# Kernel tuning notes

Measured on AMD Instinct MI355X. Metric: run time of the kernel, lower is better.

Reference implementation:

```python
"""Hybrid bidirectional encoder trunk (Griffin-style gated parallel merge).

One layer:
  h   = RMSNorm(x)
  z   = h @ W_in   (single combined input projection, columns partitioned into
        [pool channels | MLA q-latent | MLA kv-latent | MLA rope key | gate_pool | gate_mla])
  A   = multi-scale centred pooling mixer (4 channel groups, windows 2/4/8/16, mean - self,
        per-group linear map, per-channel scale)
  B   = multi-head latent attention (low-rank q and kv, decoupled rotary key, QK-norm),
        bidirectional, swept in 128-query blocks
  m   = sigmoid(g_pool) * (A @ P_pool) + sigmoid(g_mla) * (B @ P_mla)
  x   = x + m @ W_o
  x   = x + ConvGLU(RMSNorm(x))   (up-proj -> centred depthwise conv width 3 -> SiLU gate -> down-proj)

Inputs : x_prompt (BATCH, SEQ, D_MODEL), x_sample (DEC_BATCH, DEC_SEQ, D_MODEL), weights stacked
         over a leading DEPTH axis.
Outputs: (y_prompt (BATCH, SEQ, D_MODEL), y_sample (DEC_BATCH, DEC_SEQ, D_MODEL)).
"""
import math
import jax, jax.numpy as jnp
from jax import lax

D_MODEL = 4096
BATCH = 2
SEQ = 8192
DEPTH = 1
DEC_BATCH = 1
DEC_SEQ = 8192

RMS_EPS = 1e-6
POOL_WIDTH = D_MODEL // 2
POOL_WINDOWS = (2, 4, 8, 16)
N_POOL_GROUPS = len(POOL_WINDOWS)
POOL_GROUP = POOL_WIDTH // N_POOL_GROUPS
N_HEADS = 16
NOPE_DIM = 128
ROPE_DIM = 64
V_DIM = 128
QK_DIM = NOPE_DIM + ROPE_DIM
Q_LORA = D_MODEL // 4
KV_LORA = D_MODEL // 8
MLA_WIDTH = N_HEADS * V_DIM
ROPE_THETA = 10000.0
Q_BLOCK = 128
D_FF = 11008
CONV_W = 3
OFF_POOL = 0
OFF_CQ = OFF_POOL + POOL_WIDTH
OFF_CKV = OFF_CQ + Q_LORA
OFF_KR = OFF_CKV + KV_LORA
OFF_GP = OFF_KR + ROPE_DIM
OFF_GM = OFF_GP + D_MODEL
IN_COLS = OFF_GM + D_MODEL


def _rmsnorm(x, g):
    xf = x.astype(jnp.float32)
    y = xf * lax.rsqrt(jnp.mean(xf * xf, axis=-1, keepdims=True) + RMS_EPS)
    return (y * g.astype(jnp.float32)).astype(x.dtype)


def _rope_tables(S):
    inv = 1.0 / (ROPE_THETA ** (jnp.arange(0, ROPE_DIM, 2, dtype=jnp.float32) / ROPE_DIM))
    ang = jnp.arange(S, dtype=jnp.float32)[:, None] * inv[None, :]
    return jnp.cos(ang), jnp.sin(ang)


def _apply_rope(x, cos, sin):
    xf = x.astype(jnp.float32)
    x1, x2 = jnp.split(xf, 2, axis=-1)
    c = cos[None, :, None, :]
    s = sin[None, :, None, :]
    out = jnp.concatenate([x1 * c - x2 * s, x2 * c + x1 * s], axis=-1)
    return out.astype(x.dtype)


def _multiscale_pool(u):
    B, S, _ = u.shape
    ug = u.reshape(B, S, N_POOL_GROUPS, POOL_GROUP).astype(jnp.float32)
    cs = jnp.pad(jnp.cumsum(ug, axis=1), ((0, 0), (1, 0), (0, 0), (0, 0)))
    t = jnp.arange(S)
    means = []
    for gi, w in enumerate(POOL_WINDOWS):
        lo = jnp.clip(t - w // 2, 0, S)
        hi = jnp.clip(t + (w - w // 2), 0, S)
        csg = cs[:, :, gi]
        cnt = (hi - lo).astype(jnp.float32)[None, :, None]
        means.append((csg[:, hi] - csg[:, lo]) / cnt)
    mean = jnp.stack(means, axis=2)
    return (mean - ug).astype(u.dtype)


def _attention(q, k, v):
    B, S, H, Dq = q.shape
    nblk = S // Q_BLOCK
    scale = 1.0 / math.sqrt(Dq)
    qb = q.reshape(B, nblk, Q_BLOCK, H, Dq).transpose(1, 0, 2, 3, 4)

    def one_block(qi):
        s = jnp.einsum('bqhd,bkhd->bhqk', qi, k, preferred_element_type=jnp.float32) * scale
        p = jax.nn.softmax(s, axis=-1)
        return jnp.einsum('bhqk,bkhd->bqhd', p.astype(v.dtype), v)

    o = lax.map(one_block, qb)
    return o.transpose(1, 0, 2, 3, 4).reshape(B, S, H * V_DIM)


def _dwconv3(a, w, b):
    ap = jnp.pad(a, ((0, 0), (1, 1), (0, 0)))
    return ap[:, :-2] * w[0] + ap[:, 1:-1] * w[1] + ap[:, 2:] * w[2] + b


def _layer(x, norm_mix_gain, w_in, pool_w, pool_scale, q_a_norm_gain, w_uq, kv_a_norm_gain,
           w_ukv, q_norm_gain, k_norm_gain, w_branch_pool, w_branch_mla, w_o, norm_ffn_gain,
           w_up, conv_w, conv_b, w_down):
    B, S, _ = x.shape
    h = _rmsnorm(x, norm_mix_gain)
    z = h @ w_in
    u_pool = z[..., OFF_POOL:OFF_CQ]
    c_q = z[..., OFF_CQ:OFF_CKV]
    c_kv = z[..., OFF_CKV:OFF_KR]
    k_rope = z[..., OFF_KR:OFF_GP]
    g_pool = z[..., OFF_GP:OFF_GM]
    g_mla = z[..., OFF_GM:IN_COLS]

    pooled = _multiscale_pool(u_pool)
    a_out = jnp.einsum('bsgc,gcd->bsgd', pooled, pool_w).reshape(B, S, POOL_WIDTH) * pool_scale

    q = (_rmsnorm(c_q, q_a_norm_gain) @ w_uq).reshape(B, S, N_HEADS, QK_DIM)
    kv = (_rmsnorm(c_kv, kv_a_norm_gain) @ w_ukv).reshape(B, S, N_HEADS, NOPE_DIM + V_DIM)
    k_nope, v = kv[..., :NOPE_DIM], kv[..., NOPE_DIM:]
    k_r = jnp.broadcast_to(k_rope[:, :, None, :], (B, S, N_HEADS, ROPE_DIM))
    k = jnp.concatenate([k_nope, k_r], axis=-1)
    q = _rmsnorm(q, q_norm_gain)
    k = _rmsnorm(k, k_norm_gain)
    cos, sin = _rope_tables(S)
    q = jnp.concatenate([q[..., :NOPE_DIM], _apply_rope(q[..., NOPE_DIM:], cos, sin)], axis=-1)
    k = jnp.concatenate([k[..., :NOPE_DIM], _apply_rope(k[..., NOPE_DIM:], cos, sin)], axis=-1)
    b_out = _attention(q, k, v)

    m = jax.nn.sigmoid(g_pool) * (a_out @ w_branch_pool) + jax.nn.sigmoid(g_mla) * (b_out @ w_branch_mla)
    x = x + m @ w_o

    h2 = _rmsnorm(x, norm_ffn_gain)
    up = _dwconv3(h2 @ w_up, conv_w, conv_b)
    gate, val = up[..., :D_FF], up[..., D_FF:]
    return x + (jax.nn.silu(gate) * val) @ w_down


def _trunk(x, norm_mix_gain, w_in, pool_w, pool_scale, q_a_norm_gain, w_uq, kv_a_norm_gain,
           w_ukv, q_norm_gain, k_norm_gain, w_branch_pool, w_branch_mla, w_o, norm_ffn_gain,
           w_up, conv_w, conv_b, w_down):
    for l in range(DEPTH):
        x = _layer(x, norm_mix_gain[l], w_in[l], pool_w[l], pool_scale[l], q_a_norm_gain[l],
                   w_uq[l], kv_a_norm_gain[l], w_ukv[l], q_norm_gain[l], k_norm_gain[l],
                   w_branch_pool[l], w_branch_mla[l], w_o[l], norm_ffn_gain[l], w_up[l],
                   conv_w[l], conv_b[l], w_down[l])
    return x


def setup_inputs(seed: int = 0) -> dict:
    key = jax.random.key(seed)
    ks = jax.random.split(key, 20)
    f32 = jnp.float32
    L = DEPTH

    def nrm(k, shape, fan_in):
        return jax.random.normal(k, shape, f32) * (fan_in ** -0.5)

    def gain(k, n):
        return 1.0 + 0.02 * jax.random.normal(k, (L, n), f32)

    return {
        "x_prompt": jax.random.normal(ks[0], (BATCH, SEQ, D_MODEL), f32),
        "x_sample": jax.random.normal(ks[1], (DEC_BATCH, DEC_SEQ, D_MODEL), f32),
        "norm_mix_gain": gain(ks[2], D_MODEL),
        "w_in": nrm(ks[3], (L, D_MODEL, IN_COLS), D_MODEL),
        "pool_w": nrm(ks[4], (L, N_POOL_GROUPS, POOL_GROUP, POOL_GROUP), POOL_GROUP),
        "pool_scale": 1.0 + 0.1 * jax.random.normal(ks[5], (L, POOL_WIDTH), f32),
        "q_a_norm_gain": gain(ks[6], Q_LORA),
        "w_uq": nrm(ks[7], (L, Q_LORA, N_HEADS * QK_DIM), Q_LORA),
        "kv_a_norm_gain": gain(ks[8], KV_LORA),
        "w_ukv": nrm(ks[9], (L, KV_LORA, N_HEADS * (NOPE_DIM + V_DIM)), KV_LORA),
        "q_norm_gain": gain(ks[10], QK_DIM),
        "k_norm_gain": gain(ks[11], QK_DIM),
        "w_branch_pool": nrm(ks[12], (L, POOL_WIDTH, D_MODEL), POOL_WIDTH),
        "w_branch_mla": nrm(ks[13], (L, MLA_WIDTH, D_MODEL), MLA_WIDTH),
        "w_o": nrm(ks[14], (L, D_MODEL, D_MODEL), D_MODEL),
        "norm_ffn_gain": gain(ks[15], D_MODEL),
        "w_up": nrm(ks[16], (L, D_MODEL, 2 * D_FF), D_MODEL),
        "conv_w": nrm(ks[17], (L, CONV_W, 2 * D_FF), CONV_W),
        "conv_b": 0.01 * jax.random.normal(ks[18], (L, 2 * D_FF), f32),
        "w_down": nrm(ks[19], (L, D_FF, D_MODEL), D_FF),
    }


def reference(x_prompt, x_sample, norm_mix_gain, w_in, pool_w, pool_scale, q_a_norm_gain, w_uq,
              kv_a_norm_gain, w_ukv, q_norm_gain, k_norm_gain, w_branch_pool, w_branch_mla, w_o,
              norm_ffn_gain, w_up, conv_w, conv_b, w_down):
    y_prompt = _trunk(x_prompt, norm_mix_gain, w_in, pool_w, pool_scale, q_a_norm_gain, w_uq,
                      kv_a_norm_gain, w_ukv, q_norm_gain, k_norm_gain, w_branch_pool,
                      w_branch_mla, w_o, norm_ffn_gain, w_up, conv_w, conv_b, w_down)
    y_sample = _trunk(x_sample, norm_mix_gain, w_in, pool_w, pool_scale, q_a_norm_gain, w_uq,
                      kv_a_norm_gain, w_ukv, q_norm_gain, k_norm_gain, w_branch_pool,
                      w_branch_mla, w_o, norm_ffn_gain, w_up, conv_w, conv_b, w_down)
    return (y_prompt, y_sample)
```

## Files before the change

### kernel.hip

```cpp
#include <hip/hip_runtime.h>
#include <cstdio>
#include <cstdint>
namespace pg8 {
#define PG8_LAS __attribute__((address_space(3)))
typedef unsigned short bf16_t;
typedef short bf16x8 __attribute__((ext_vector_type(8)));
typedef float f32x4 __attribute__((ext_vector_type(4)));
typedef unsigned u32x4 __attribute__((ext_vector_type(4)));
constexpr int BM = 256, BK = 64, HALF = 128, HTB = HALF * BK * 2  , STAGE_BYTES = 8 * HTB, NXCD = 8, WGM = 8;

__host__ __device__ __forceinline__ int lds_byte(int r, int c) { const int st = (r >> 4) * 2 + (c >> 5), rr = r & 15, cc = c & 31, ob = rr * 64 + cc * 2; return st * 1024 + (ob ^ (((ob >> 9) & 1) << 5)); }
__host__ __device__ __forceinline__ void stage_rc(int b, int& R, int& C) { const int st = b / 1024, sb = b % 1024, swz = sb ^ (((sb >> 9) & 1) << 5); R = (st >> 1) * 16 + swz / 64; C = (st & 1) * 32 + (swz % 64) / 2; }
__host__ __device__ __forceinline__ int perm32(int rho) { const int n = rho >> 4, i = rho & 15; return 8 * (i >> 2) + 4 * n + (i & 3); }

struct Unit { int pm, pn; };
struct Gemm { const bf16_t* A; const bf16_t* Bt; int M, N, K; };

struct StaticOrder {
    int nM, nN, nwg, G, c;
    __host__ __device__ void init(int M, int N, int G_, int c_) { nM = M / BM; nN = N / BM; nwg = nM * nN; G = G_; c = c_; }
    __host__ __device__ bool next(int i, Unit& u) const {
        const long L = (long)i * G + c; if (L >= nwg) return false;
        int wgid = (int)L; { const int q = nwg / NXCD, r = nwg % NXCD, xcd = wgid % NXCD, off = wgid / NXCD; wgid = (xcd < r ? xcd * (q + 1) : r * (q + 1) + (xcd - r) * q) + off; }
        const int nig = WGM * nN, gid = wgid / nig, fm = gid * WGM, gsz = (nM - fm) < WGM ? (nM - fm) : WGM;
// ... 53 lines not shown
#pragma unroll
                for (int bj = 0; bj < 2; ++bj) st8(rowp + bj * HALF, acc[ai][bj][m][0], acc[ai][bj][m][1]); }
    }
};
struct EpiPool {
    static constexpr bool PERM = true, AFTER_DRAIN = false;
    bf16_t* O; const float* scale;
    __device__ __forceinline__ void operator()(const f32x4 (&acc)[2][2][4][2], const Unit& u, int wr, int wc, int fr, int fq) const {
        const int g = u.pm / 96, row0 = (u.pm % 96) * BM + wr * 64 + fr, col0 = g * 512 + (u.pn & 1) * 256 + wc * 32 + 8 * fq;
        f32x4 sv[2][2];
#pragma unroll
        for (int bj = 0; bj < 2; ++bj)
#pragma unroll
            for (int n = 0; n < 2; ++n) sv[bj][n] = *(const f32x4*)(scale + col0 + bj * HALF + 4 * n);
#pragma unroll
        for (int ai = 0; ai < 2; ++ai)
#pragma unroll
            for (int m = 0; m < 4; ++m) { bf16_t* rowp = O + (size_t)(row0 + ai * HALF + m * 16) * 2048 + col0;
#pragma unroll
                for (int bj = 0; bj < 2; ++bj) st8(rowp + bj * HALF, acc[ai][bj][m][0] * sv[bj][0], acc[ai][bj][m][1] * sv[bj][1]); }
    }
};
struct EpiGateA {
    static constexpr bool PERM = true, AFTER_DRAIN = false;
    bf16_t* T; const bf16_t* ZG;
    __device__ __forceinline__ void operator()(const f32x4 (&acc)[2][2][4][2], const Unit& u, int wr, int wc, int fr, int fq) const {
        const int row0 = u.pm * BM + wr * 64 + fr, col0 = u.pn * BM + wc * 32 + 8 * fq;
#pragma unroll
        for (int ai = 0; ai < 2; ++ai)
#pragma unroll
            for (int m = 0; m < 4; ++m) { const size_t r = (size_t)(row0 + ai * HALF + m * 16);
#pragma unroll
                for (int bj = 0; bj < 2; ++bj) { f32x4 g0, g1; ld8(ZG + r * 8192 + col0 + bj * HALF, g0, g1);
                    st8(T + r * 4096 + col0 + bj * HALF, acc[ai][bj][m][0] * sig4(g0), acc[ai][bj][m][1] * sig4(g1)); } }
    }
};
struct EpiGateB {
    static constexpr bool PERM = true, AFTER_DRAIN = false;
    const bf16_t* T; bf16_t* Mo; const bf16_t* ZG;
    __device__ __forceinline__ void operator()(const f32x4 (&acc)[2][2][4][2], const Unit& u, int wr, int wc, int fr, int fq) const {
        const int row0 = u.pm * BM + wr * 64 + fr, col0 = u.pn * BM + wc * 32 + 8 * fq;
#pragma unroll
        for (int ai = 0; ai < 2; ++ai)
#pragma unroll
            for (int m = 0; m < 4; ++m) { const size_t r = (size_t)(row0 + ai * HALF + m * 16);
#pragma unroll
                for (int bj = 0; bj < 2; ++bj) { f32x4 g0, g1, t0, t1; ld8(ZG + r * 8192 + 4096 + col0 + bj * HALF, g0, g1); ld8(T + r * 4096 + col0 + bj * HALF, t0, t1);
                    st8(Mo + r * 4096 + col0 + bj * HALF, t0 + acc[ai][bj][m][0] * sig4(g0), t1 + acc[ai][bj][m][1] * sig4(g1)); } }
    }
};
struct EpiResX {
    static constexpr bool PERM = false, AFTER_DRAIN = false;
    const float *xp, *xs; float* out;
    __device__ __forceinline__ void operator()(const f32x4 (&acc)[2][2][4][2], const Unit& u, int wr, int wc, int fr, int fq) const {
        const float* xb = (u.pm < 64) ? xp + (size_t)u.pm * BM * 4096 : xs + (size_t)(u.pm - 64) * BM * 4096;
        float* ob = out + (size_t)u.pm * BM * 4096;
        const int rl0 = wr * 64 + fr, col0 = u.pn * BM + wc * 32 + 4 * fq;
#pragma unroll
        for (int ai = 0; ai < 2; ++ai)
#pragma unroll
            for (int m = 0; m < 4; ++m) { const size_t off = (size_t)(rl0 + ai * HALF + m * 16) * 4096 + col0;
#pragma unroll
                for (int bj = 0; bj < 2; ++bj)
#pragma unroll
                    for (int n = 0; n < 2; ++n) { const f32x4 xv = *(const f32x4*)(xb + off + bj * HALF + n * 16); *(f32x4*)(ob + off + bj * HALF + n * 16) = xv + acc[ai][bj][m][n]; }
                asm volatile("" ::: "memory"); }
    }
};
struct EpiResOut {
    static constexpr bool PERM = false, AFTER_DRAIN = false;
    float* out;
    __device__ __forceinline__ void operator()(const f32x4 (&acc)[2][2][4][2], const Unit& u, int wr, int wc, int fr, int fq) const {
        float* ob = out + (size_t)u.pm * BM * 4096;
        const int rl0 = wr * 64 + fr, col0 = u.pn * BM + wc * 32 + 4 * fq;
#pragma unroll
        for (int ai = 0; ai < 2; ++ai)
#pragma unroll
            for (int m = 0; m < 4; ++m) { const size_t off = (size_t)(rl0 + ai * HALF + m * 16) * 4096 + col0;
#pragma unroll
                for (int bj = 0; bj < 2; ++bj)
#pragma unroll
                    for (int n = 0; n < 2; ++n) { const f32x4 xv = *(const f32x4*)(ob + off + bj * HALF + n * 16); *(f32x4*)(ob + off + bj * HALF + n * 16) = xv + acc[ai][bj][m][n]; }
                asm volatile("" ::: "memory"); }
    }
};
template <class Epi, class Sched, bool ALIGN_EPI = false, bool SP2 = false>
__device__ __forceinline__ void gemm_phase(PG8_LAS unsigned char* lds, const Gemm g, const Sched& S, const Epi& E) {
    int tid_l = threadIdx.x; asm volatile("" : "+v"(tid_l));
    const int tid = tid_l, wid = __builtin_amdgcn_readfirstlane(tid >> 6), lane = tid & 63, wr = wid >> 2, wc = wid & 3, fr = lane & 15, fq = lane >> 4;
    const int K = g.K, nt = K / BK;
    unsigned voffA[2], voffB[2];
#pragma unroll
    for (int i = 0; i < 2; ++i) { int R, C; stage_rc(tid * 16 + i * 8192, R, C); const int Rb = Epi::PERM ? ((R & ~31) + perm32(R & 31)) : R;
        voffA[i] = (unsigned)(R * K + C) * 2u; voffB[i] = (unsigned)(Rb * K + C) * 2u; }
    const size_t kstep = (size_t)(BK * 2);
    const size_t hstep = (size_t)HALF * K * 2;
    const size_t tstep = 2 * hstep;
    const unsigned ldsw = (unsigned)wid * 1024u;
    const int aoff = lds_byte(wr * 64 + fr, fq * 8), boff = lds_byte(wc * 32 + fr, fq * 8);
#define PG8_SA(b, h) (((b) * 2 + (h)) * HTB)
#define PG8_SB(b, h) ((4 + (b) * 2 + (h)) * HTB)
#define PG8_STAGE(bufoff, gbase, voff) do { _Pragma("unroll") for (int _i = 0; _i < 2; ++_i) \
        __builtin_amdgcn_global_load_lds((const unsigned*)((const char*)(gbase) + (voff)[_i]), (PG8_LAS unsigned*)(lds + (bufoff) + ldsw + _i * 8192), 16, 0, 0); } while (0)
#define PG8_LDA(dst, b, h) do { _Pragma("unroll") for (int m = 0; m < 4; ++m) _Pragma("unroll") for (int k = 0; k < 2; ++k) dst[m][k] = *(const PG8_LAS bf16x8*)(lds + PG8_SA(b, h) + aoff + m * 2048 + k * 1024); } while (0)
#define PG8_LDB(dst, b, h) do { _Pragma("unroll") for (int n = 0; n < 2; ++n) _Pragma("unroll") for (int k = 0; k < 2; ++k) dst[n][k] = *(const PG8_LAS bf16x8*)(lds + PG8_SB(b, h) + boff + n * 2048 + k * 1024); } while (0)
#define PG8_MMA(ai, bj, At, Bt) do { __builtin_amdgcn_s_setprio(1); _Pragma("unroll") for (int m = 0; m < 4; ++m) _Pragma("unroll") for (int n = 0; n < 2; ++n) _Pragma("unroll") for (int k = 0; k < 2; ++k) \
        acc[ai][bj][m][n] = __builtin_amdgcn_mfma_f32_16x16x32_bf16(Bt[n][k], At[m][k], acc[ai][bj][m][n], 0, 0, 0); __builtin_amdgcn_s_setprio(0); } while (0)
#define PG8_WAIT_V(n) asm volatile("s_waitcnt vmcnt(" #n ")" ::: "memory")
#define PG8_WAIT_L(n) asm volatile("s_waitcnt lgkmcnt(" #n ")" ::: "memory")
#define PG8_BAR __builtin_amdgcn_s_barrier()
#define PG8_SCHED __builtin_amdgcn_sched_barrier(0)
    Unit cur, nxt; int ui = 0;
    if (!S.next(0, cur)) return;
    f32x4 acc[2][2][4][2];
#pragma unroll
    for (int a = 0; a < 2; ++a)
#pragma unroll
        for (int b = 0; b < 2; ++b)
#pragma unroll
            for (int m = 0; m < 4; ++m)
#pragma unroll
                for (int n = 0; n < 2; ++n) acc[a][b][m][n] = (f32x4){0.f, 0.f, 0.f, 0.f};
    bf16x8 At[4][2], B0[2][2], B1[2][2];
    const char* cA = (const char*)g.A + (size_t)cur.pm * tstep; const char* cB = (const char*)g.Bt + (size_t)cur.pn * tstep;
    S.a_ready(cur);
    if constexpr (SP2) {
        PG8_STAGE(PG8_SB(0, 0), cB, voffB); PG8_STAGE(PG8_SB(0, 1), cB + hstep, voffB); PG8_STAGE(PG8_SA(0, 0), cA, voffA); PG8_STAGE(PG8_SA(0, 1), cA + hstep, voffA);
        if (wr == 1) PG8_BAR;
        PG8_WAIT_V(2); PG8_BAR;
        PG8_STAGE(PG8_SB(1, 0), cB + kstep, voffB); PG8_STAGE(PG8_SA(1, 0), cA + kstep, voffA); PG8_STAGE(PG8_SB(1, 1), cB + hstep + kstep, voffB);
        PG8_WAIT_V(6); PG8_BAR;
    } else {
        PG8_STAGE(PG8_SB(0, 0), cB, voffB); PG8_STAGE(PG8_SA(0, 0), cA, voffA); PG8_STAGE(PG8_SB(0, 1), cB + hstep, voffB); PG8_STAGE(PG8_SA(0, 1), cA + hstep, voffA);
        if (wr == 1) PG8_BAR;
        PG8_WAIT_V(4); PG8_BAR;
        PG8_STAGE(PG8_SB(1, 0), cB + kstep, voffB); PG8_STAGE(PG8_SA(1, 0), cA + kstep, voffA); PG8_STAGE(PG8_SB(1, 1), cB + hstep + kstep, voffB);
        PG8_WAIT_V(6); PG8_BAR;
    }
    for (;;) {
        const bool has_next = S.next(ui + 1, nxt);
        const char* nA = has_next ? (const char*)g.A + (size_t)nxt.pm * tstep : cA; const char* nB = has_next ? (const char*)g.Bt + (size_t)nxt.pn * tstep : cB;
        for (int t = 0; t < nt; t += 2) {
            const bool last = (t == nt - 2);
            const char* a1 = cA + (size_t)(t + 1) * kstep;
            const char* a2 = last ? nA : cA + (size_t)(t + 2) * kstep; const char* b2 = last ? nB : cB + (size_t)(t + 2) * kstep;
            const char* a3 = a2 + kstep; const char* b3 = b2 + kstep;
            if (last && has_next) S.a_ready(nxt);
            if constexpr (SP2) {
            PG8_LDB(B0, 0, 0); PG8_LDB(B1, 0, 1); PG8_SCHED; PG8_LDA(At, 0, 0); PG8_STAGE(PG8_SA(1, 1), a1 + hstep, voffA);
            PG8_WAIT_V(8); PG8_WAIT_L(0); PG8_BAR; PG8_MMA(0, 0, At, B0); PG8_MMA(0, 1, At, B1); PG8_BAR; PG8_SCHED;
            PG8_LDA(At, 0, 1); PG8_STAGE(PG8_SB(0, 0), b2, voffB); PG8_STAGE(PG8_SB(0, 1), b2 + hstep, voffB); PG8_STAGE(PG8_SA(0, 0), a2, voffA);
            PG8_WAIT_V(8); PG8_WAIT_L(0); PG8_BAR; PG8_MMA(1, 0, At, B0); PG8_MMA(1, 1, At, B1); PG8_BAR; PG8_SCHED;
            PG8_LDB(B0, 1, 0); PG8_LDB(B1, 1, 1); PG8_SCHED; PG8_LDA(At, 1, 0); PG8_STAGE(PG8_SA(0, 1), a2 + hstep, voffA);
            PG8_WAIT_V(8); PG8_WAIT_L(0); PG8_BAR; PG8_MMA(0, 0, At, B0); PG8_MMA(0, 1, At, B1); PG8_BAR; PG8_SCHED;
            PG8_LDA(At, 1, 1); PG8_STAGE(PG8_SB(1, 0), b3, voffB); PG8_STAGE(PG8_SB(1, 1), b3 + hstep, voffB); PG8_STAGE(PG8_SA(1, 0), a3, voffA);
            PG8_WAIT_V(8); PG8_WAIT_L(0); PG8_BAR; PG8_MMA(1, 0, At, B0); PG8_MMA(1, 1, At, B1); PG8_BAR; PG8_SCHED;
            } else {
            PG8_LDB(B0, 0, 0); PG8_SCHED; PG8_LDA(At, 0, 0); PG8_STAGE(PG8_SA(1, 1), a1 + hstep, voffA);
            PG8_WAIT_L(8); PG8_BAR; PG8_WAIT_L(0); PG8_MMA(0, 0, At, B0); PG8_BAR; PG8_SCHED;
            PG8_LDB(B1, 0, 1); PG8_STAGE(PG8_SB(0, 0), b2, voffB);
            PG8_BAR; PG8_WAIT_L(0); PG8_MMA(0, 1, At, B1); PG8_BAR;
            PG8_LDA(At, 0, 1); PG8_STAGE(PG8_SA(0, 0), a2, voffA);
            PG8_BAR; PG8_WAIT_L(0); PG8_MMA(1, 0, At, B0); PG8_BAR; PG8_SCHED;
            PG8_STAGE(PG8_SB(0, 1), b2 + hstep, voffB);
            PG8_WAIT_V(6); PG8_BAR; PG8_MMA(1, 1, At, B1); PG8_BAR;
            PG8_LDB(B0, 1, 0); PG8_SCHED; PG8_LDA(At, 1, 0); PG8_STAGE(PG8_SA(0, 1), a2 + hstep, voffA);
// ... 110 lines not shown
  const s16x4 l0 = tr_read<v_rd_off(D0, 0, 0)>(vb), h0 = tr_read<v_rd_off(D0, 0, 1)>(vb), l1 = tr_read<v_rd_off(D0, 1, 0)>(vb), h1 = tr_read<v_rd_off(D0, 1, 1)>(vb);
  const s16x4 l2 = tr_read<v_rd_off(D0, 2, 0)>(vb), h2 = tr_read<v_rd_off(D0, 2, 1)>(vb), l3 = tr_read<v_rd_off(D0, 3, 0)>(vb), h3 = tr_read<v_rd_off(D0, 3, 1)>(vb);
  asm volatile("s_waitcnt lgkmcnt(0)" ::: "memory"); ATT_SBAR();
#define ATT_PK(L, H) (bf16x8){L[0], L[1], L[2], L[3], H[0], H[1], H[2], H[3]}
  od = __builtin_amdgcn_mfma_f32_32x32x16_bf16(pa0, ATT_PK(l0, h0), od, 0, 0, 0);
  od = __builtin_amdgcn_mfma_f32_32x32x16_bf16(pa1, ATT_PK(l1, h1), od, 0, 0, 0);
  od = __builtin_amdgcn_mfma_f32_32x32x16_bf16(pa2, ATT_PK(l2, h2), od, 0, 0, 0);
  od = __builtin_amdgcn_mfma_f32_32x32x16_bf16(pa3, ATT_PK(l3, h3), od, 0, 0, 0);
#undef ATT_PK
}
__device__ __forceinline__ void pv_d0(f32x16 (&o)[4], int vb, bf16x8 pa0, bf16x8 pa1, bf16x8 pa2, bf16x8 pa3) {
  pv_one<0>(o[0], vb, pa0, pa1, pa2, pa3); pv_one<1>(o[1], vb, pa0, pa1, pa2, pa3); pv_one<2>(o[2], vb, pa0, pa1, pa2, pa3); pv_one<3>(o[3], vb, pa0, pa1, pa2, pa3);
}

__device__ __forceinline__ void attn_unit(const bf16_t* __restrict__ Qb, const bf16_t* __restrict__ Kh, const bf16_t* __restrict__ Vh, bf16_t* __restrict__ Ob, ATT_LAS unsigned char* lds) {
  int tid_l = threadIdx.x; asm volatile("" : "+v"(tid_l));
  const int tid = tid_l, wid = tid >> 6, lane = tid & 63, r32 = lane & 31, hi = lane >> 5;
  ATT_LAS unsigned char* Kl = lds + OFF_K; ATT_LAS unsigned char* Vl = lds + OFF_V;
  ATT_LAS float* scr = (ATT_LAS float*)(lds + OFF_SCR) + wid * 64; ATT_LAS float* li_l = scr; ATT_LAS float* al_l = scr + 32;
  float m_reg = -1e30f, l_reg = 0.f; f32x16 o[4] = {}; bf16x8 qr[12];
  const bf16_t* Qw = Qb + (size_t)(wid * 32 + r32) * LDQ + hi * 8;
#pragma unroll
  for (int d0 = 0; d0 < 12; ++d0) qr[d0] = *(const bf16x8*)(Qw + d0 * 16);
  int kg[3], kl[3];
#pragma unroll
  for (int i = 0; i < 3; ++i) { const int idx = tid + 512 * i, row = idx / 24, c16 = idx % 24; kg[i] = row * LDK + c16 * 8; kl[i] = row * KROW + c16 * 16; }
  const int sr = tid >> 4, sc = (tid & 15) * 8;
  const int vg0 = sr * LDV + sc, vg1 = (32 + sr) * LDV + sc, vl0 = v_st(sr, sc), vl1 = v_st(32 + sr, sc);
  const int vb0 = (int)(unsigned)(uintptr_t)Vl + v_rd_base(lane);
  bf16x8 ks0, ks1, ks2, vs0, vs1;
#define ATT_SLOAD(key0) do { const bf16_t* kp = Kh + (size_t)(key0) * LDK; const bf16_t* vp = Vh + (size_t)(key0) * LDV; \
    ks0 = *(const bf16x8*)(kp + kg[0]); ks1 = *(const bf16x8*)(kp + kg[1]); ks2 = *(const bf16x8*)(kp + kg[2]); vs0 = *(const bf16x8*)(vp + vg0); vs1 = *(const bf16x8*)(vp + vg1); } while (0)
#define ATT_SWRITE(b) do { *(ATT_LAS bf16x8*)(Kl + (b) * SHM_K + kl[0]) = ks0; *(ATT_LAS bf16x8*)(Kl + (b) * SHM_K + kl[1]) = ks1; *(ATT_LAS bf16x8*)(Kl + (b) * SHM_K + kl[2]) = ks2; \
    *(ATT_LAS bf16x8*)(Vl + (b) * SHM_V + vl0) = vs0; *(ATT_LAS bf16x8*)(Vl + (b) * SHM_V + vl1) = vs1; } while (0)
  constexpr int NT = SEQ / 64;
  ATT_SLOAD(0); ATT_SWRITE(0); __syncthreads();
  for (int j = 0; j < NT; ++j) {
    const int b = j & 1;
    if (j + 1 < NT) ATT_SLOAD((j + 1) * 64);
    f32x16 p0, p1; float mn, al; bf16x8 pa0, pa1, pa2, pa3;
    qkt(p0, p1, Kl + b * SHM_K, qr, r32, hi);
    partialSM(p0, p1, m_reg, mn, al);
    if (__any(al < 1.f)) { if (hi == 0) al_l[r32] = al; asm volatile("s_waitcnt lgkmcnt(0)" ::: "memory");
#pragma unroll
      for (int d = 0; d < 4; ++d)
#pragma unroll
        for (int r = 0; r < 16; ++r) o[d][r] *= al_l[crow(r, hi)]; }
    finishSM(p0, p1, al, l_reg, pa0, pa1, pa2, pa3);
    pv_d0(o, vb0 + b * SHM_V, pa0, pa1, pa2, pa3);
    if (j + 1 < NT) ATT_SWRITE(b ^ 1);
    __syncthreads();
  }
  if (hi == 0) li_l[r32] = l_reg;
  asm volatile("s_waitcnt lgkmcnt(0)" ::: "memory");
  float rli[16];
#pragma unroll
  for (int r = 0; r < 16; ++r) rli[r] = __builtin_amdgcn_rcpf(li_l[crow(r, hi)]);
  bf16_t* Ow = Ob + (size_t)(wid * 32) * LDO;
#pragma unroll
  for (int r = 0; r < 16; ++r) { const int orow = crow(r, hi);
#pragma unroll
    for (int d0 = 0; d0 < 4; ++d0) { const float v = o[d0][r] * rli[r]; Ow[(size_t)orow * LDO + d0 * 32 + r32] = (bf16_t)(cvtpk(v, v) & 0xffffu); } }
#undef ATT_SLOAD
#undef ATT_SWRITE
}
}

constexpr int NWAVES = 8;
constexpr int M = 24576, DM = 4096, SEQ = 8192, NSEQ = 3, MP = 16384;
constexpr int DFF = 11008, NUP = 22016, NIN = 12032;
constexpr float RMS_EPS = 1e-6f;
constexpr size_t MiB = 1u << 20;
constexpr size_t WS_CTL = 0, CTL_ZERO_BYTES = 1 * MiB;
constexpr size_t WS_ROPE = 1 * MiB;
constexpr size_t WS_BPOOL = 4 * MiB, WS_BUQ = 6 * MiB, WS_BUKV = 12 * MiB, WS_BBP = 16 * MiB, WS_BBM = 32 * MiB, WS_BO = 48 * MiB, WS_BIN = 80 * MiB;
constexpr size_t WS_A = 176 * MiB;
constexpr size_t WS_B = 368 * MiB;
constexpr size_t WS_ZK = 536 * MiB;
constexpr size_t WS_ZG = 548 * MiB;
constexpr size_t WS_AO = 932 * MiB;
constexpr size_t WS_F = 1028 * MiB;
constexpr size_t WS_BOUT = 1220 * MiB;
constexpr size_t WS_END1 = 1316 * MiB;
constexpr size_t WS_BUP = 4 * MiB, WS_BDOWN = 176 * MiB, WS_H2 = 262 * MiB, WS_U = 454 * MiB, WS_ACT = 798 * MiB, WS_END2 = 970 * MiB;
constexpr size_t WS_NEED = WS_END1;
constexpr int CW_TMO = 0, CW_CODE = 1, CW_BAR = 4096;
constexpr int RING_OFF = 0, RING_BYTES = 131072;
constexpr int LDSCTL_OFF = RING_BYTES, MISC_OFF = LDSCTL_OFF + 320;
constexpr int LDS_BYTES = 147456;

#define GAS __attribute__((address_space(1)))
#define LAS __attribute__((address_space(3)))
typedef unsigned short bf16;
typedef unsigned v4u __attribute__((ext_vector_type(4)));
typedef unsigned v2u __attribute__((ext_vector_type(2)));
typedef float f32x4 __attribute__((ext_vector_type(4)));
typedef GAS unsigned gu32;
#define RLX_AGENT __ATOMIC_RELAXED, __HIP_MEMORY_SCOPE_AGENT
#define LDS_WAIT() asm volatile("s_waitcnt lgkmcnt(0)" ::: "memory")
#define VM_WAIT() asm volatile("s_waitcnt vmcnt(0)" ::: "memory")
__device__ __forceinline__ unsigned f2bf(float f) { unsigned u = __builtin_bit_cast(unsigned, f); return (u + 0x7fffu + ((u >> 16) & 1u)) >> 16; }
__device__ __forceinline__ unsigned pk2(float lo, float hi) { return f2bf(lo) | (f2bf(hi) << 16); }
__device__ __forceinline__ float bflo(unsigned w) { return __uint_as_float(w << 16); }
__device__ __forceinline__ float bfhi(unsigned w) { return __uint_as_float(w & 0xffff0000u); }
__device__ __forceinline__ void unpack8(const v4u w, float (&v)[8]) { v[0] = bflo(w.x); v[1] = bfhi(w.x); v[2] = bflo(w.y); v[3] = bfhi(w.y); v[4] = bflo(w.z); v[5] = bfhi(w.z); v[6] = bflo(w.w); v[7] = bfhi(w.w); }
__device__ __forceinline__ v4u pack8(const float (&v)[8]) { v4u w; w.x = pk2(v[0], v[1]); w.y = pk2(v[2], v[3]); w.z = pk2(v[4], v[5]); w.w = pk2(v[6], v[7]); return w; }
#define XB_TMO      128
#define XB_XCNT(j)  (256  + 64 * (j))
#define XB_XSUB(j)  (1280 + 64 * (j))
#define XB_XGEN(j)  (2304 + 64 * (j))
#define XB_TOP      3328
#define XB_TOPGEN   3392
#define XCD_BAR_WORDS 3456
#define XB_SPIN_CAP (1u << 18)

__device__ __forceinline__ unsigned xb_ld(unsigned* p)              { return __hip_atomic_load(p, __ATOMIC_RELAXED, __HIP_MEMORY_SCOPE_AGENT); }
__device__ __forceinline__ unsigned xb_add(unsigned* p, unsigned v) { return __hip_atomic_fetch_add(p, v, __ATOMIC_RELAXED, __HIP_MEMORY_SCOPE_AGENT); }
__device__ __forceinline__ unsigned xb_xcc_id() { return (unsigned)__builtin_amdgcn_s_getreg((3 << 11) | 20) & 0xFu; }
#define XB_SPIN(cond, bar) do { unsigned _sp = 0; while (cond) { __builtin_amdgcn_s_sleep(1); \
    if ((++_sp & 255u) == 0u) { if (xb_ld(&(bar)[XB_TMO])) break; if (_sp > XB_SPIN_CAP) { atomicAdd(&(bar)[XB_TMO], 1u); break; } } } } while (0)

struct XcdBarrier {
    unsigned* bar; unsigned x;
    volatile LAS unsigned* st;
};

__device__ __forceinline__ XcdBarrier xcd_barrier_post(unsigned* bar, volatile LAS unsigned* st) {
    XcdBarrier b; b.bar = bar; b.x = xb_xcc_id(); b.st = st;
    if (threadIdx.x == 0) (void)xb_add(&bar[XB_XCNT(b.x)], 1u);
    return b;
}
__device__ __forceinline__ void xcd_barrier_complete(unsigned* bar, unsigned x, unsigned& nloc, unsigned& nx) {
    const unsigned G = gridDim.x * gridDim.y * gridDim.z;
    unsigned sum, cnt, mine, sp = 0u;
    for (;;) {
        sum = 0u; cnt = 0u; mine = 0u;
#pragma unroll
        for (unsigned j = 0; j < 16; ++j) { const unsigned c = xb_ld(&bar[XB_XCNT(j)]); sum += c; cnt += (c > 0u) ? 1u : 0u; mine = (j == x) ? c : mine; }
        if (sum == G) break;
        __builtin_amdgcn_s_sleep(1);
        if ((++sp & 255u) == 0u) { if (xb_ld(&bar[XB_TMO])) break; if (sp > XB_SPIN_CAP) { atomicAdd(&bar[XB_TMO], 1u); break; } }
    }
    nloc = mine > 0u ? mine : 1u; nx = cnt > 0u ? cnt : 1u;
}

__device__ __forceinline__ void xcd_barrier(const XcdBarrier& b) {
    asm volatile("s_waitcnt vmcnt(0)" ::: "memory");
    __syncthreads();
    if (threadIdx.x == 0) {
        unsigned* bar = b.bar;
        __builtin_amdgcn_s_waitcnt(0);
        unsigned nloc = b.st[0], nx = b.st[1];
        if (nloc == 0u) { xcd_barrier_complete(bar, b.x, nloc, nx); b.st[0] = nloc; b.st[1] = nx; }
        const unsigned old = xb_add(&bar[XB_XSUB(b.x)], 1u);
        const unsigned gen = old / nloc;
        if (old + 1u == (gen + 1u) * nloc) {
            __builtin_amdgcn_fence(__ATOMIC_RELEASE, "agent");
            asm volatile("s_waitcnt vmcnt(0)" ::: "memory");
            const unsigned og = xb_add(&bar[XB_TOP], 1u);
            const unsigned tg = og / nx;
            if (og + 1u == (tg + 1u) * nx) xb_add(&bar[XB_TOPGEN], 1u);
            else XB_SPIN(xb_ld(&bar[XB_TOPGEN]) == tg, bar);
            __builtin_amdgcn_fence(__ATOMIC_ACQUIRE, "agent");
            xb_add(&bar[XB_XGEN(b.x)], 1u);
            asm volatile("s_waitcnt vmcnt(0)" ::: "memory");
        } else {
            XB_SPIN(xb_ld(&bar[XB_XGEN(b.x)]) == gen, bar);
            __builtin_amdgcn_fence(__ATOMIC_ACQUIRE, "agent");
            asm volatile("s_waitcnt vmcnt(0)" ::: "memory");
        }
    }
    __syncthreads();
// ... 190 lines not shown
                for (int c = 0; c < 4; ++c) unpack8(*(const GAS v4u*)(kp + 32 * s4 + 8 * c), v[c]);
                unpack8(*(const GAS v4u*)(rp + 8 * s4), v[4]); unpack8(*(const GAS v4u*)(rp + 32 + 8 * s4), v[5]); }
            float ss = 0.f;
#pragma unroll
            for (int c = 0; c < 6; ++c)
#pragma unroll
                for (int j = 0; j < 8; ++j) ss += v[c][j] * v[c][j];
            ss += __shfl_xor(ss, 1); ss += __shfl_xor(ss, 2);
            const float r = 1.0f / sqrtf(ss * (1.f / 192.f) + RMS_EPS);
#pragma unroll
            for (int c = 0; c < 6; ++c) { const int d = (c < 4) ? 32 * s4 + 8 * c : (c == 4 ? 128 + 8 * s4 : 160 + 8 * s4);
                const GAS f32x4* gp = (const GAS f32x4*)(gain + d); const f32x4 g0 = gp[0], g1 = gp[1];
#pragma unroll
                for (int j = 0; j < 4; ++j) { v[c][j] *= r * g0[j]; v[c][4 + j] *= r * g1[j]; } }
#pragma unroll
            for (int j = 0; j < 8; ++j) { const float x1 = v[4][j], x2 = v[5][j]; v[4][j] = x1 * cs[j] - x2 * sn[j]; v[5][j] = x2 * cs[j] + x1 * sn[j]; }
            bf16* op = (which == 0) ? Qb + (size_t)m * 3072 + h * 192 : Kb + (size_t)m * 3072 + h * 192;
#pragma unroll
            for (int c = 0; c < 4; ++c) *(GAS v4u*)(op + 32 * s4 + 8 * c) = pack8(v[c]);
            *(GAS v4u*)(op + 128 + 8 * s4) = pack8(v[4]); *(GAS v4u*)(op + 160 + 8 * s4) = pack8(v[5]);
        }
    }
    }
    GRID_BAR();
#endif
#if (PHM >> 5) & 1
    {
        kptr_t kp = karg(); unsigned char* ws = KWS();
        bf16* Qb = (bf16*)(ws + WS_B); bf16* KV = (bf16*)(ws + WS_F); bf16* Kb = (bf16*)(ws + WS_A); bf16* BOUT = (bf16*)(ws + WS_BOUT);
        for (int i = 0;; ++i) {
            int pair, qb;
            if (G == 256) { pair = i * 8 + (bx & 7); qb = bx >> 3; if (pair >= 48) break; }
            else { const int L = i * G + bx; if (L >= 48 * 32) break; pair = L >> 5; qb = L & 31; }
            const int sq = pair >> 4, h = pair & 15; const size_t tok0 = (size_t)sq * SEQ + (size_t)qb * 256;
            att::attn_unit(Qb + tok0 * 3072 + h * 192, Kb + (size_t)sq * SEQ * 3072 + h * 192, KV + (size_t)sq * SEQ * 4096 + h * 256 + 128, BOUT + tok0 * 2048 + h * 128, lds + RING_OFF);
        }
    }
    GRID_BAR();
#endif
#if (PHM >> 6) & 1
    {
        kptr_t kp = karg(); unsigned char* ws = KWS();
        bf16* AO = (bf16*)(ws + WS_AO); bf16* BOUT = (bf16*)(ws + WS_BOUT); bf16* Bbp = (bf16*)(ws + WS_BBP); bf16* Bbm = (bf16*)(ws + WS_BBM);
        bf16* Tb = (bf16*)(ws + WS_A); bf16* Mb = (bf16*)(ws + WS_F); bf16* ZG = (bf16*)(ws + WS_ZG);
    {
        pg8::Gemm g{AO, Bbp, M, 4096, 2048}; pg8::StaticOrder S; S.init(M, 4096, G, bx);
        pg8::EpiGateA E{Tb, ZG};
        pg8::gemm_phase<pg8::EpiGateA, pg8::StaticOrder, true, true>(lds + RING_OFF, g, S, E);
    }
    {
        pg8::Gemm g{BOUT, Bbm, M, 4096, 2048}; pg8::StaticOrder S; S.init(M, 4096, G, bx);
        pg8::EpiGateB E{Tb, Mb, ZG};
        pg8::gemm_phase<pg8::EpiGateB, pg8::StaticOrder, true, true>(lds + RING_OFF, g, S, E);
    }
    }
    GRID_BAR();
#endif
#if (PHM >> 7) & 1
    {
        kptr_t kp = karg(); unsigned char* ws = KWS(); const float* x_prompt = KIN(0); const float* x_sample = KIN(1); float* out = KOUT();
        bf16* Mb = (bf16*)(ws + WS_F); bf16* Bo = (bf16*)(ws + WS_BO);
        pg8::Gemm g{Mb, Bo, M, 4096, 4096}; pg8::StaticOrder S; S.init(M, 4096, G, bx);
        pg8::EpiResX E{x_prompt, x_sample, out};
        pg8::gemm_phase<pg8::EpiResX, pg8::StaticOrder, true, true>(lds + RING_OFF, g, S, E);
    }
    GRID_BAR();
#endif
#if (PHM >> 8) & 1
    {
        kptr_t kp = karg(); unsigned char* ws = KWS(); const float* norm_ffn_gain = KIN(15); const float* w_up = KIN(16); const float* w_down = KIN(19); float* out = KOUT();
        bf16* Bup = (bf16*)(ws + WS_BUP); bf16* Bdown = (bf16*)(ws + WS_BDOWN); bf16* H2 = (bf16*)(ws + WS_H2);
        constexpr int I_UP = 64 * 688, I_DOWN = 172 * 128;
        for (int it = gw; it < I_UP + I_DOWN; it += NGW) {
            int r = it;
            if (r < I_UP) { const int n0 = 32 * (r % 688); const int nn = (n0 < DFF) ? n0 : n0 - DFF; const int drow = 256 * (nn >> 7) + (nn & 127) + ((n0 < DFF) ? 0 : 128);
                tr_item(w_up, NUP, Bup, 4096, 64 * (r / 688), n0, drow, scr, lane); continue; } r -= I_UP;
            tr_item(w_down, 4096, Bdown, DFF, 64 * (r / 128), 32 * (r % 128), 32 * (r % 128), scr, lane);
        }
        for (int m = gw; m < M; m += NGW) rms_row_4096(out + (size_t)m * DM, norm_ffn_gain, H2 + (size_t)m * DM, lane);
    }
    GRID_BAR();
#endif
#if (PHM >> 9) & 1
#pragma unroll
    for (int sq = 0; sq < NSEQ; ++sq) {
        {
            kptr_t kp = karg(); unsigned char* ws = KWS(); bf16* H2 = (bf16*)(ws + WS_H2); bf16* Bup = (bf16*)(ws + WS_BUP); bf16* Ub = (bf16*)(ws + WS_U);
            pg8::Gemm g{H2 + (size_t)sq * SEQ * DM, Bup, SEQ, NUP, DM}; pg8::StaticOrder S; S.init(SEQ, NUP, G, bx);
            pg8::EpiBf E{Ub, NUP};
            pg8::gemm_phase<pg8::EpiBf, pg8::StaticOrder, true, true>(lds + RING_OFF, g, S, E);
        }
        GRID_BAR();
        {
        kptr_t kp = karg(); unsigned char* ws = KWS(); const float* conv_w = KIN(17); const float* conv_b = KIN(18); bf16* Ub = (bf16*)(ws + WS_U); bf16* ACT = (bf16*)(ws + WS_ACT);
        for (int idx = gt; idx < SEQ * 1376; idx += NGT) {
            const int t = idx / 1376, ch = idx % 1376, tile = ch >> 4, j8 = (ch & 15) * 8, c = tile * 128 + j8;
            const bf16* up = Ub + (size_t)t * NUP + tile * 256 + j8;
            float gm[8], g0[8], gp[8], vm[8], v0[8], vp[8];
            const v4u zero = {0u, 0u, 0u, 0u};
            unpack8(t > 0 ? *(const GAS v4u*)(up - NUP) : zero, gm); unpack8(*(const GAS v4u*)(up), g0); unpack8(t < SEQ - 1 ? *(const GAS v4u*)(up + NUP) : zero, gp);
            unpack8(t > 0 ? *(const GAS v4u*)(up - NUP + 128) : zero, vm); unpack8(*(const GAS v4u*)(up + 128), v0); unpack8(t < SEQ - 1 ? *(const GAS v4u*)(up + NUP + 128) : zero, vp);
            float a[8];
#pragma unroll
            for (int j = 0; j < 8; ++j) {
                const float gg = gm[j] * conv_w[c + j] + g0[j] * conv_w[NUP + c + j] + gp[j] * conv_w[2 * NUP + c + j] + conv_b[c + j];
                const float vv = vm[j] * conv_w[DFF + c + j] + v0[j] * conv_w[NUP + DFF + c + j] + vp[j] * conv_w[2 * NUP + DFF + c + j] + conv_b[DFF + c + j];
                a[j] = gg * __builtin_amdgcn_rcpf(1.0f + __expf(-gg)) * vv; }
            *(GAS v4u*)(ACT + (size_t)t * DFF + c) = pack8(a);
        }
        }
        GRID_BAR();
        {
            kptr_t kp = karg(); unsigned char* ws = KWS(); float* out = KOUT(); bf16* ACT = (bf16*)(ws + WS_ACT); bf16* Bdown = (bf16*)(ws + WS_BDOWN);
            pg8::Gemm g{ACT, Bdown, SEQ, 4096, DFF}; pg8::StaticOrder S; S.init(SEQ, 4096, G, bx);
            pg8::EpiResOut E{out + (size_t)sq * SEQ * DM};
            pg8::gemm_phase<pg8::EpiResOut, pg8::StaticOrder, true, true>(lds + RING_OFF, g, S, E);
        }
    }
#endif
}

extern "C" void kernel_launch(void* const* d_in, const int* in_sizes, int n_in, void* d_out, int out_size, void* d_ws, size_t ws_size, hipStream_t stream) {
    static int grid = 0;
    if (grid == 0) {
        if (n_in != 20 || in_sizes[0] != MP * DM || in_sizes[1] != (M - MP) * DM || out_size != M * DM || ws_size < WS_NEED) {
            fprintf(stderr, "kernel_launch: shape mismatch (n_in %d, in0 %d, in1 %d, out %d, ws %zu, need %zu); nothing launched\n", n_in, n_in > 0 ? in_sizes[0] : -1, n_in > 1 ? in_sizes[1] : -1, out_size, ws_size, (size_t)WS_NEED); grid = -1; return; }
        int dev = 0, cus = 0, per_cu = 0;
        if (hipGetDevice(&dev) != hipSuccess || hipDeviceGetAttribute(&cus, hipDeviceAttributeMultiprocessorCount, dev) != hipSuccess) { fprintf(stderr, "kernel_launch: device query failed\n"); grid = -1; return; }
        if (hipFuncSetAttribute((const void*)fwd_kernel, hipFuncAttributeMaxDynamicSharedMemorySize, LDS_BYTES) != hipSuccess) { fprintf(stderr, "kernel_launch: hipFuncSetAttribute failed\n"); grid = -1; return; }
        if (hipOccupancyMaxActiveBlocksPerMultiprocessor(&per_cu, (const void*)fwd_kernel, NWAVES * 64, LDS_BYTES) != hipSuccess || per_cu < 1)
            fprintf(stderr, "kernel_launch: note: occupancy query reports %d workgroups per CU\n", per_cu);
        (void)hipGetLastError();
        grid = cus;
    }
    if (grid < 0) return;
    if (hipMemsetAsync((char*)d_ws + WS_CTL, 0, CTL_ZERO_BYTES, stream) != hipSuccess) { fprintf(stderr, "kernel_launch: memset failed\n"); return; }
    Args a{};
    for (int i = 0; i < 20; ++i) a.in[i] = (const float*)d_in[i];
    a.out = (float*)d_out; a.ws = (unsigned char*)d_ws;
    hipLaunchKernelGGL(fwd_kernel, dim3(grid), dim3(NWAVES * 64), LDS_BYTES, stream, a);
    const hipError_t le = hipPeekAtLastError();
    if (le != hipSuccess) fprintf(stderr, "kernel_launch: launch failed: %s\n", hipGetErrorName(le));
}
```

Baseline: 12.72 ms.

## Fuse ConvGLU depthwise conv and SiLU gate into up-projection GEMM epilogue

The up-projection GEMM epilogue now computes the width-3 depthwise conv and SiLU gating in registers. It exchanges neighbouring rows through a small LDS scratch and writes the activation directly, so the full bf16 up-projection buffer is never written and read back. Rows on 64-row block edges, whose neighbours live in other tiles, are saved to a side buffer and fixed up by a small follow-up pass. The FFN is also run over all three sequences as one large GEMM chain instead of a per-sequence loop, which removes grid barriers. In exchange the epilogue gets heavier, LDS use grows, and the boundary logic is fragile.

```diff
diff --git a/kernel.hip b/kernel.hip
--- a/kernel.hip
+++ b/kernel.hip
@@ -159,6 +159,63 @@
 #pragma unroll
                     for (int n = 0; n < 2; ++n) { const f32x4 xv = *(const f32x4*)(ob + off + bj * HALF + n * 16); *(f32x4*)(ob + off + bj * HALF + n * 16) = xv + acc[ai][bj][m][n]; }
                 asm volatile("" ::: "memory"); }
+    }
+};
+
+typedef unsigned u32x2 __attribute__((ext_vector_type(2)));
+__device__ __forceinline__ float silu_(float x) { return x * __builtin_amdgcn_rcpf(1.0f + __builtin_amdgcn_exp2f(-1.4426950408889634f * x)); }
+constexpr int CONV_SLICE_BYTES = 66 * 32;
+__device__ __forceinline__ void st4(bf16_t* p, const f32x4 v) { u32x2 w; w.x = cvt_pk_bf16(v[0], v[1]); w.y = cvt_pk_bf16(v[2], v[3]); *(u32x2*)p = w; }
+struct EpiConvGlu {
+    static constexpr bool PERM = false, AFTER_DRAIN = false;
+    bf16_t* ACT; bf16_t* SIDE; const float* cw; const float* cb; PG8_LAS unsigned char* scr;
+    __device__ __forceinline__ void conv4(const f32x4 (&a)[4][2], int n, const float* wp, const float* bp, PG8_LAS unsigned char* sl, f32x4 (&out)[4]) const {
+        const f32x4 w0 = *(const f32x4*)(wp), w1 = *(const f32x4*)(wp + 22016), w2 = *(const f32x4*)(wp + 2 * 22016), bb = *(const f32x4*)(bp);
+#pragma unroll
+        for (int m = 0; m < 4; ++m) { u32x2 w; w.x = cvt_pk_bf16(a[m][n][0], a[m][n][1]); w.y = cvt_pk_bf16(a[m][n][2], a[m][n][3]); *(PG8_LAS u32x2*)(sl + m * 512) = w; }
+        asm volatile("s_waitcnt lgkmcnt(0)" ::: "memory");
+        u32x2 pv[4], nx[4];
+#pragma unroll
+        for (int m = 0; m < 4; ++m) { pv[m] = *(const PG8_LAS u32x2*)(sl + m * 512 - 32); nx[m] = *(const PG8_LAS u32x2*)(sl + m * 512 + 32); }
+        asm volatile("s_waitcnt lgkmcnt(0)" ::: "memory");
+#pragma unroll
+        for (int m = 0; m < 4; ++m) {
+            const float p[4] = {__uint_as_float(pv[m].x << 16), __uint_as_float(pv[m].x & 0xffff0000u), __uint_as_float(pv[m].y << 16), __uint_as_float(pv[m].y & 0xffff0000u)};
+            const float q[4] = {__uint_as_float(nx[m].x << 16), __uint_as_float(nx[m].x & 0xffff0000u), __uint_as_float(nx[m].y << 16), __uint_as_float(nx[m].y & 0xffff0000u)};
+#pragma unroll
+            for (int i = 0; i < 4; ++i) out[m][i] = fmaf(w0[i], p[i], fmaf(w1[i], a[m][n][i], fmaf(w2[i], q[i], bb[i])));
+        }
+    }
+    __device__ __forceinline__ void operator()(const f32x4 (&acc)[2][2][4][2], const Unit& u, int wr, int wc, int fr_in, int fq_in) const {
+        int fr = fr_in, fq = fq_in; asm volatile("" : "+v"(fr), "+v"(fq));
+        const int chan0 = u.pn * 128 + wc * 32 + 4 * fq;
+        const bool e0 = (fr == 0), e15 = (fr == 15);
+        PG8_LAS unsigned char* sl = scr + (wr * 4 + wc) * CONV_SLICE_BYTES + (1 + fr) * 32 + fq * 8;
+#pragma unroll
+        for (int ai = 0; ai < 2; ++ai) {
+            const int blk = u.pm * 4 + ai * 2 + wr;
+#pragma unroll
+            for (int bj = 0; bj < 2; ++bj)
+#pragma unroll
+                for (int n = 0; n < 2; ++n) { const int col = u.pn * 256 + bj * 128 + wc * 32 + 16 * n + 4 * fq;
+                    if (fr < 2) st4(SIDE + ((size_t)blk * 4 + fr) * 22016 + col, acc[ai][bj][0][n]);
+                    if (fr >= 14) st4(SIDE + ((size_t)blk * 4 + (fr - 12)) * 22016 + col, acc[ai][bj][3][n]); }
+#pragma unroll
+            for (int n = 0; n < 2; ++n) {
+                f32x4 cg[4], cv[4];
+                asm volatile("" ::: "memory");
+                conv4(acc[ai][0], n, cw + chan0 + 16 * n, cb + chan0 + 16 * n, sl, cg);
+                conv4(acc[ai][1], n, cw + 11008 + chan0 + 16 * n, cb + 11008 + chan0 + 16 * n, sl, cv);
+#pragma unroll
+                for (int m = 0; m < 4; ++m) {
+                    f32x4 r;
+#pragma unroll
+                    for (int i = 0; i < 4; ++i) r[i] = silu_(cg[m][i]) * cv[m][i];
+                    const bool skip = (m == 0 && e0) || (m == 3 && e15);
+                    if (!skip) st4(ACT + (size_t)(u.pm * BM + ai * HALF + wr * 64 + m * 16 + fr) * 11008 + chan0 + 16 * n, r);
+                }
+            }
+        }
     }
 };
 template <class Epi, class Sched, bool ALIGN_EPI = false, bool SP2 = false>
@@ -435,12 +492,13 @@
 constexpr size_t WS_F = 1028 * MiB;
 constexpr size_t WS_BOUT = 1220 * MiB;
 constexpr size_t WS_END1 = 1316 * MiB;
-constexpr size_t WS_BUP = 4 * MiB, WS_BDOWN = 176 * MiB, WS_H2 = 262 * MiB, WS_U = 454 * MiB, WS_ACT = 798 * MiB, WS_END2 = 970 * MiB;
+constexpr size_t WS_BUP = 4 * MiB, WS_BDOWN = 176 * MiB, WS_H2 = 262 * MiB, WS_ACT = 454 * MiB, WS_SIDE = 970 * MiB, WS_END2 = 1036 * MiB;
 constexpr size_t WS_NEED = WS_END1;
 constexpr int CW_TMO = 0, CW_CODE = 1, CW_BAR = 4096;
 constexpr int RING_OFF = 0, RING_BYTES = 131072;
 constexpr int LDSCTL_OFF = RING_BYTES, MISC_OFF = LDSCTL_OFF + 320;
-constexpr int LDS_BYTES = 147456;
+constexpr int CONVSCR_OFF = LDSCTL_OFF + 512;
+constexpr int LDS_BYTES = 149504;
 
 #define GAS __attribute__((address_space(1)))
 #define LAS __attribute__((address_space(3)))
@@ -797,40 +855,44 @@
     GRID_BAR();
 #endif
 #if (PHM >> 9) & 1
-#pragma unroll
-    for (int sq = 0; sq < NSEQ; ++sq) {
-        {
-            kptr_t kp = karg(); unsigned char* ws = KWS(); bf16* H2 = (bf16*)(ws + WS_H2); bf16* Bup = (bf16*)(ws + WS_BUP); bf16* Ub = (bf16*)(ws + WS_U);
-            pg8::Gemm g{H2 + (size_t)sq * SEQ * DM, Bup, SEQ, NUP, DM}; pg8::StaticOrder S; S.init(SEQ, NUP, G, bx);
-            pg8::EpiBf E{Ub, NUP};
-            pg8::gemm_phase<pg8::EpiBf, pg8::StaticOrder, true, true>(lds + RING_OFF, g, S, E);
-        }
-        GRID_BAR();
-        {
-        kptr_t kp = karg(); unsigned char* ws = KWS(); const float* conv_w = KIN(17); const float* conv_b = KIN(18); bf16* Ub = (bf16*)(ws + WS_U); bf16* ACT = (bf16*)(ws + WS_ACT);
-        for (int idx = gt; idx < SEQ * 1376; idx += NGT) {
-            const int t = idx / 1376, ch = idx % 1376, tile = ch >> 4, j8 = (ch & 15) * 8, c = tile * 128 + j8;
-            const bf16* up = Ub + (size_t)t * NUP + tile * 256 + j8;
-            float gm[8], g0[8], gp[8], vm[8], v0[8], vp[8];
+    {
+        kptr_t kp = karg(); unsigned char* ws = KWS(); const float* conv_w = KIN(17); const float* conv_b = KIN(18);
+        bf16* H2 = (bf16*)(ws + WS_H2); bf16* Bup = (bf16*)(ws + WS_BUP); bf16* ACT = (bf16*)(ws + WS_ACT); bf16* SIDE = (bf16*)(ws + WS_SIDE);
+        pg8::Gemm g{H2, Bup, M, NUP, DM}; pg8::StaticOrder S; S.init(M, NUP, G, bx);
+        pg8::EpiConvGlu E{ACT, SIDE, conv_w, conv_b, lds + CONVSCR_OFF};
+        pg8::gemm_phase<pg8::EpiConvGlu, pg8::StaticOrder, true, true>(lds + RING_OFF, g, S, E);
+    }
+    GRID_BAR();
+    {
+        kptr_t kp = karg(); unsigned char* ws = KWS(); const float* conv_w = KIN(17); const float* conv_b = KIN(18);
+        bf16* ACT = (bf16*)(ws + WS_ACT); const bf16* SIDE = (const bf16*)(ws + WS_SIDE);
+        for (int idx = gt; idx < 768 * 1376; idx += NGT) {
+            const int rw = idx / 1376, ch = idx % 1376, blk = rw >> 1, last = rw & 1, tile = ch >> 4, j8 = (ch & 15) * 8, c = tile * 128 + j8, col = tile * 256 + j8;
+            const bf16* sb = SIDE + (size_t)blk * 4 * NUP + col;
             const v4u zero = {0u, 0u, 0u, 0u};
-            unpack8(t > 0 ? *(const GAS v4u*)(up - NUP) : zero, gm); unpack8(*(const GAS v4u*)(up), g0); unpack8(t < SEQ - 1 ? *(const GAS v4u*)(up + NUP) : zero, gp);
-            unpack8(t > 0 ? *(const GAS v4u*)(up - NUP + 128) : zero, vm); unpack8(*(const GAS v4u*)(up + 128), v0); unpack8(t < SEQ - 1 ? *(const GAS v4u*)(up + NUP + 128) : zero, vp);
-            float a[8];
+            v4u gmv, g0v, gpv, vmv, v0v, vpv;
+            if (!last) { const bool has = (blk & 127) != 0;
+                gmv = has ? *(const GAS v4u*)(sb - NUP) : zero; vmv = has ? *(const GAS v4u*)(sb - NUP + 128) : zero;
+                g0v = *(const GAS v4u*)(sb); v0v = *(const GAS v4u*)(sb + 128); gpv = *(const GAS v4u*)(sb + NUP); vpv = *(const GAS v4u*)(sb + NUP + 128); }
+            else { const bool has = (blk & 127) != 127;
+                gmv = *(const GAS v4u*)(sb + 2 * NUP); vmv = *(const GAS v4u*)(sb + 2 * NUP + 128); g0v = *(const GAS v4u*)(sb + 3 * NUP); v0v = *(const GAS v4u*)(sb + 3 * NUP + 128);
+                gpv = has ? *(const GAS v4u*)(sb + 4 * NUP) : zero; vpv = has ? *(const GAS v4u*)(sb + 4 * NUP + 128) : zero; }
+            float gm[8], g0[8], gp[8], vm[8], v0[8], vp[8], a[8];
+            unpack8(gmv, gm); unpack8(g0v, g0); unpack8(gpv, gp); unpack8(vmv, vm); unpack8(v0v, v0); unpack8(vpv, vp);
 #pragma unroll
             for (int j = 0; j < 8; ++j) {
                 const float gg = gm[j] * conv_w[c + j] + g0[j] * conv_w[NUP + c + j] + gp[j] * conv_w[2 * NUP + c + j] + conv_b[c + j];
                 const float vv = vm[j] * conv_w[DFF + c + j] + v0[j] * conv_w[NUP + DFF + c + j] + vp[j] * conv_w[2 * NUP + DFF + c + j] + conv_b[DFF + c + j];
                 a[j] = gg * __builtin_amdgcn_rcpf(1.0f + __expf(-gg)) * vv; }
-            *(GAS v4u*)(ACT + (size_t)t * DFF + c) = pack8(a);
+            *(GAS v4u*)(ACT + ((size_t)blk * 64 + (last ? 63 : 0)) * DFF + c) = pack8(a);
         }
-        }
-        GRID_BAR();
-        {
-            kptr_t kp = karg(); unsigned char* ws = KWS(); float* out = KOUT(); bf16* ACT = (bf16*)(ws + WS_ACT); bf16* Bdown = (bf16*)(ws + WS_BDOWN);
-            pg8::Gemm g{ACT, Bdown, SEQ, 4096, DFF}; pg8::StaticOrder S; S.init(SEQ, 4096, G, bx);
-            pg8::EpiResOut E{out + (size_t)sq * SEQ * DM};
-            pg8::gemm_phase<pg8::EpiResOut, pg8::StaticOrder, true, true>(lds + RING_OFF, g, S, E);
-        }
+    }
+    GRID_BAR();
+    {
+        kptr_t kp = karg(); unsigned char* ws = KWS(); float* out = KOUT(); bf16* ACT = (bf16*)(ws + WS_ACT); bf16* Bdown = (bf16*)(ws + WS_BDOWN);
+        pg8::Gemm g{ACT, Bdown, M, 4096, DFF}; pg8::StaticOrder S; S.init(M, 4096, G, bx);
+        pg8::EpiResOut E{out};
+        pg8::gemm_phase<pg8::EpiResOut, pg8::StaticOrder, true, true>(lds + RING_OFF, g, S, E);
     }
 #endif
 }
```

New measurement: 12.09 ms. 5.0% less time.
